# Kernel tuning notes

Hardware: AMD Instinct MI355X
Metric: run time of the kernel (lower is better)

The kernel has to match this reference:

```python
"""Hybrid chunk-causal streaming-encoder trunk with Hymba-style parallel head groups.

Each of DEPTH layers computes
    x = x + 0.5 * SwiGLU_1(RMSNorm(x))
    h = RMSNorm(x);  P = h @ W_in   (one combined projection, columns split among all head groups)
    y = concat_heads[ FoX forgetting-attention heads | RetNet retention heads | chunked gMLP groups ]
    y = per-head RMSNorm(y) * gain ; retention heads additionally gated by swish(g)
    x = x + y @ W_o
    x = x + 0.5 * SwiGLU_2(RMSNorm(x))
and the trunk ends with one RMSNorm.

Inputs : x (BATCH, SEQ, D_MODEL) float32; per-layer parameters stacked on a leading DEPTH axis.
Output : (BATCH, SEQ, D_MODEL)
"""
import jax
import jax.numpy as jnp
from jax import lax
import numpy as np

D_MODEL = 2048
BATCH = 4
SEQ = 4096
DEPTH = 4

CHUNK = 64
HEAD_DIM = 128
N_MIX_HEADS = D_MODEL // HEAD_DIM
FOX_HEADS = N_MIX_HEADS // 2
RET_HEADS = N_MIX_HEADS // 4
GMLP_GROUPS = N_MIX_HEADS - FOX_HEADS - RET_HEADS
FOX_W = FOX_HEADS * HEAD_DIM
RET_W = RET_HEADS * HEAD_DIM
GMLP_W = GMLP_GROUPS * HEAD_DIM
MIX_W = FOX_W + RET_W + GMLP_W
IN_SPLIT_SIZES = (FOX_W, FOX_W, FOX_W, FOX_HEADS, RET_W, RET_W, RET_W, RET_W, GMLP_W, GMLP_W)
IN_COLS = sum(IN_SPLIT_SIZES)
FOX_Q_BLOCK = 128
GMLP_CHUNK = 128
D_FF = ((8 * D_MODEL // 3 + 255) // 256) * 256
ROPE_BASE = 10000.0
RET_GAMMA_BASE = 5.0
EPS = 1e-6


def rmsnorm(x, g):
    x32 = x.astype(jnp.float32)
    y = x32 * lax.rsqrt(jnp.mean(x32 * x32, axis=-1, keepdims=True) + EPS)
    return (y * g.astype(jnp.float32)).astype(x.dtype)


def swiglu(h, w_gate, w_up, w_down):
    return (jax.nn.silu(h @ w_gate) * (h @ w_up)) @ w_down


def rope(x, pos):
    half = x.shape[-1] // 2
    inv_freq = ROPE_BASE ** (-jnp.arange(half, dtype=jnp.float32) / half)
    ang = pos[:, None] * inv_freq[None, :]
    cos = jnp.cos(ang)[None, :, None, :]
    sin = jnp.sin(ang)[None, :, None, :]
    x1, x2 = x[..., :half], x[..., half:]
    return jnp.concatenate([x1 * cos - x2 * sin, x1 * sin + x2 * cos], axis=-1)


def forgetting_attention(q, k, v, log_f):
    S = q.shape[1]
    scale = q.shape[-1] ** -0.5
    c = jnp.transpose(jnp.cumsum(log_f, axis=1), (0, 2, 1))
    outs = []
    for i in range(S // FOX_Q_BLOCK):
        q0, q1 = i * FOX_Q_BLOCK, (i + 1) * FOX_Q_BLOCK
        s = jnp.einsum("bqhd,bkhd->bhqk", q[:, q0:q1], k[:, :q1]) * scale
        s = s + c[:, :, q0:q1, None] - c[:, :, None, :q1]
        causal = jnp.arange(q0, q1)[:, None] >= jnp.arange(q1)[None, :]
        s = jnp.where(causal[None, None], s, -jnp.inf)
        p = jax.nn.softmax(s, axis=-1)
        outs.append(jnp.einsum("bhqk,bkhd->bqhd", p, v[:, :q1]))
    return jnp.concatenate(outs, axis=1)


def retention(q, k, v):
    B, S, H, D = q.shape
    N = S // CHUNK
    log_g = jnp.log1p(-jnp.exp2(-(RET_GAMMA_BASE + jnp.arange(H, dtype=jnp.float32))))
    k = k * (D ** -0.5)
    qc = q.reshape(B, N, CHUNK, H, D)
    kc = k.reshape(B, N, CHUNK, H, D)
    vc = v.reshape(B, N, CHUNK, H, D)
    idx = jnp.arange(CHUNK, dtype=jnp.float32)
    diff = idx[:, None] - idx[None, :]
    decay_mask = jnp.where(diff[None] >= 0, jnp.exp(jnp.maximum(diff, 0.0)[None] * log_g[:, None, None]), 0.0)
    scores = jnp.einsum("bnchd,bnshd->bnhcs", qc, kc) * decay_mask[None, None]
    o_inner = jnp.einsum("bnhcs,bnshe->bnche", scores, vc)
    zeta = jnp.exp((CHUNK - 1 - idx)[:, None] * log_g[None, :])
    kv = jnp.einsum("bnshd,bnshe->nbhde", kc * zeta[None, None, :, :, None], vc)
    chunk_decay = jnp.exp(CHUNK * log_g)[None, :, None, None]

    def step(state, kv_n):
        return state * chunk_decay + kv_n, state

    _, state_prev = lax.scan(step, jnp.zeros((B, H, D, D), jnp.float32), kv)
    xi = jnp.exp((idx + 1.0)[:, None] * log_g[None, :])
    o_cross = jnp.einsum("bnchd,nbhde->bnche", qc, state_prev) * xi[None, None, :, :, None]
    return (o_inner + o_cross).reshape(B, S, H, D)


def chunk_gmlp(u, v, ln_g, ln_b, w_s, b_s):
    B, S, G, Dg = v.shape
    mu = jnp.mean(v, axis=-1, keepdims=True)
    var = jnp.mean(jnp.square(v - mu), axis=-1, keepdims=True)
    v = (v - mu) * lax.rsqrt(var + EPS) * ln_g.reshape(G, Dg) + ln_b.reshape(G, Dg)
    v = v.reshape(B, S // GMLP_CHUNK, GMLP_CHUNK, G, Dg)
    tril = jnp.tril(jnp.ones((GMLP_CHUNK, GMLP_CHUNK), jnp.float32))
    v_mix = jnp.einsum("gts,bnsgc->bntgc", w_s * tril[None], v) + jnp.transpose(b_s)[None, None, :, :, None]
    return u * v_mix.reshape(B, S, G, Dg)


def hybrid_mixer(h, w_in, fox_b_f, gmlp_ln_g, gmlp_ln_b, gmlp_w_s, gmlp_b_s, out_norm, w_out):
    B, S, _ = h.shape
    f32 = jnp.float32
    proj = (h @ w_in).astype(f32)
    splits = np.cumsum(IN_SPLIT_SIZES)[:-1].tolist()
    fq, fk, fv, fz, rq, rk, rv, rg, gu, gv = jnp.split(proj, splits, axis=-1)

    def heads(t):
        return t.reshape(B, S, -1, HEAD_DIM)

    log_f = jax.nn.log_sigmoid(fz + fox_b_f.astype(f32))
    y_a = forgetting_attention(heads(fq), heads(fk), heads(fv), log_f)
    pos = jnp.arange(S, dtype=f32)
    y_b = retention(rope(heads(rq), pos), rope(heads(rk), pos), heads(rv))
    y_c = chunk_gmlp(heads(jax.nn.gelu(gu)), heads(jax.nn.gelu(gv)), gmlp_ln_g.astype(f32),
                     gmlp_ln_b.astype(f32), gmlp_w_s.astype(f32), gmlp_b_s.astype(f32))
    y = jnp.concatenate([y_a, y_b, y_c], axis=2)
    y = y * lax.rsqrt(jnp.mean(y * y, axis=-1, keepdims=True) + EPS) * out_norm.astype(f32).reshape(N_MIX_HEADS, HEAD_DIM)
    y_a, y_b, y_c = jnp.split(y, [FOX_HEADS, FOX_HEADS + RET_HEADS], axis=2)
    y = jnp.concatenate([y_a, y_b * jax.nn.silu(heads(rg)), y_c], axis=2).reshape(B, S, MIX_W)
    return y.astype(h.dtype) @ w_out


def setup_inputs(seed: int = 0) -> dict:
    key = jax.random.key(seed)
    ks = jax.random.split(key, 20)
    f32 = jnp.float32

    def nrm(k, shape, fan_in):
        return jax.random.normal(k, shape, f32) * (fan_in ** -0.5)

    def gain(k, shape):
        return 1.0 + 0.02 * jax.random.normal(k, shape, f32)

    return {
        "x": jax.random.normal(ks[0], (BATCH, SEQ, D_MODEL), f32),
        "ffn1_norm": gain(ks[1], (DEPTH, D_MODEL)),
        "ffn1_w_gate": nrm(ks[2], (DEPTH, D_MODEL, D_FF), D_MODEL),
        "ffn1_w_up": nrm(ks[3], (DEPTH, D_MODEL, D_FF), D_MODEL),
        "ffn1_w_down": nrm(ks[4], (DEPTH, D_FF, D_MODEL), D_FF),
        "mix_norm": gain(ks[5], (DEPTH, D_MODEL)),
        "w_in": nrm(ks[6], (DEPTH, D_MODEL, IN_COLS), D_MODEL),
        "fox_b_f": jax.random.uniform(ks[7], (DEPTH, FOX_HEADS), f32, 1.0, 5.0),
        "gmlp_ln_g": gain(ks[8], (DEPTH, GMLP_W)),
        "gmlp_ln_b": 0.02 * jax.random.normal(ks[9], (DEPTH, GMLP_W), f32),
        "gmlp_w_s": nrm(ks[10], (DEPTH, GMLP_GROUPS, GMLP_CHUNK, GMLP_CHUNK), GMLP_CHUNK),
        "gmlp_b_s": 1.0 + 0.1 * jax.random.normal(ks[11], (DEPTH, GMLP_GROUPS, GMLP_CHUNK), f32),
        "out_norm": gain(ks[12], (DEPTH, MIX_W)),
        "w_out": nrm(ks[13], (DEPTH, MIX_W, D_MODEL), MIX_W),
        "ffn2_norm": gain(ks[14], (DEPTH, D_MODEL)),
        "ffn2_w_gate": nrm(ks[15], (DEPTH, D_MODEL, D_FF), D_MODEL),
        "ffn2_w_up": nrm(ks[16], (DEPTH, D_MODEL, D_FF), D_MODEL),
        "ffn2_w_down": nrm(ks[17], (DEPTH, D_FF, D_MODEL), D_FF),
        "final_norm": gain(ks[18], (D_MODEL,)),
    }


def reference(x, ffn1_norm, ffn1_w_gate, ffn1_w_up, ffn1_w_down, mix_norm, w_in, fox_b_f,
              gmlp_ln_g, gmlp_ln_b, gmlp_w_s, gmlp_b_s, out_norm, w_out, ffn2_norm,
              ffn2_w_gate, ffn2_w_up, ffn2_w_down, final_norm):
    for l in range(DEPTH):
        x = x + 0.5 * swiglu(rmsnorm(x, ffn1_norm[l]), ffn1_w_gate[l], ffn1_w_up[l], ffn1_w_down[l])
        x = x + hybrid_mixer(rmsnorm(x, mix_norm[l]), w_in[l], fox_b_f[l], gmlp_ln_g[l], gmlp_ln_b[l],
                             gmlp_w_s[l], gmlp_b_s[l], out_norm[l], w_out[l])
        x = x + 0.5 * swiglu(rmsnorm(x, ffn2_norm[l]), ffn2_w_gate[l], ffn2_w_up[l], ffn2_w_down[l])
    return rmsnorm(x, final_norm)
```

## Files before the change

### kernel.hip

```cpp
#include <hip/hip_runtime.h>
#include <cstdio>
#include <cstdint>

#ifndef MK_SPLIT
#define MK_SPLIT 0
#endif

#ifndef PROBE_MASK
#define PROBE_MASK 0u
#endif
#ifndef NAIVE_MASK
#define NAIVE_MASK 0
#endif
#ifndef PROBE_NULLEPI
#define PROBE_NULLEPI 0
#endif
#ifndef PROBE_REP
#define PROBE_REP 1
#endif
#define LAS __attribute__((address_space(3)))
#define GAS __attribute__((address_space(1)))
typedef unsigned short bf16_t;
typedef short bf16x8 __attribute__((ext_vector_type(8)));
typedef float f32x4 __attribute__((ext_vector_type(4)));
// ... 642 lines not shown
        const float rs = rsqrtf(wave_sum(a * a + b * b) * (1.0f / 128.0f) + EPS);
        const unsigned gp = *(const unsigned*)(G + t * 128 + 2 * lane);
        *(unsigned*)(Y + (size_t)t * DM + 2 * lane) = pk2(a * rs * bf2f(gp & 0xffffu), b * rs * bf2f(gp >> 16)); }
    __syncthreads();
}
__device__ __forceinline__ void attn_naive(const bf16_t* FQ, const bf16_t* FK, const bf16_t* FV, const float* cum, bf16_t* Y, int gw, int ngw, int lane) {
    const int sub = lane & 3, rl = lane >> 2;
    for (int it = gw; it < 4 * 2048; it += ngw) {
        const int vw = it & 2047, i = it >> 11;
        const int bh = (vw >> 7) + ((i >> 1) << 4), gg = vw & 127, g = (i & 1) ? 255 - gg : gg, t = g * 16 + rl;
        float q[32], o[32];
        { const u32x4* qp = (const u32x4*)(FQ + ((size_t)bh * SEQ + t) * HD + sub * 32);
#pragma unroll
          for (int j = 0; j < 4; ++j) { float f[8]; unpack8(qp[j], f);
#pragma unroll
              for (int k = 0; k < 8; ++k) q[j * 8 + k] = f[k] * 0.08838834764831845f; } }
#pragma unroll
        for (int j = 0; j < 32; ++j) o[j] = 0.f;
        float m = -1e30f, l = 0.f; const float ct = cum[(size_t)bh * SEQ + t];
        const int smax = g * 16 + 15;
        for (int s = 0; s <= smax; ++s) {
            const u32x4* kp = (const u32x4*)(FK + ((size_t)bh * SEQ + s) * HD + sub * 32);
            float d = 0.f;
#pragma unroll
            for (int j = 0; j < 4; ++j) { float f[8]; unpack8(kp[j], f);
#pragma unroll
                for (int k = 0; k < 8; ++k) d += q[j * 8 + k] * f[k]; }
            d += __shfl_xor(d, 1); d += __shfl_xor(d, 2);
            const float logit = d + ct - cum[(size_t)bh * SEQ + s];
            const bool valid = s <= t;
            const float mn = valid ? fmaxf(m, logit) : m;
            const float corr = __expf(m - mn), p = valid ? __expf(logit - mn) : 0.f;
            l = l * corr + p; m = mn;
            const u32x4* vp = (const u32x4*)(FV + ((size_t)bh * SEQ + s) * HD + sub * 32);
#pragma unroll
            for (int j = 0; j < 4; ++j) { float f[8]; unpack8(vp[j], f);
#pragma unroll
                for (int k = 0; k < 8; ++k) o[j * 8 + k] = o[j * 8 + k] * corr + p * f[k]; }
        }
        const float inv = 1.0f / l; float ss = 0.f;
#pragma unroll
        for (int j = 0; j < 32; ++j) { o[j] *= inv; ss += o[j] * o[j]; }
        ss += __shfl_xor(ss, 1); ss += __shfl_xor(ss, 2);
        const float rs = rsqrtf(ss * (1.0f / 128.0f) + EPS);
        const int b = bh >> 3, h = bh & 7;
        bf16_t* yp = Y + ((size_t)(b * SEQ + t)) * DM + h * HD + sub * 32;
#pragma unroll
        for (int j = 0; j < 4; ++j) { u32x4 wv; wv.x = pk2(o[j * 8] * rs, o[j * 8 + 1] * rs); wv.y = pk2(o[j * 8 + 2] * rs, o[j * 8 + 3] * rs); wv.z = pk2(o[j * 8 + 4] * rs, o[j * 8 + 5] * rs); wv.w = pk2(o[j * 8 + 6] * rs, o[j * 8 + 7] * rs);
            *(u32x4*)(yp + j * 8) = wv; }
    }
}


namespace fa {
constexpr int NW = 8, QBLK = 32, KVBLK = 64, QB = 256, D = 128;
constexpr int SHM_V = 16384, SHM_K = 16384;
constexpr int OFF_WS = 2 * SHM_V + 2 * SHM_K;
constexpr int OFF_CS = OFF_WS + NW * 64 * 4;
constexpr int LDS_NEED = OFF_CS + SEQ * 4;
constexpr float C2 = 1.4426950408889634f * 0.08838834764831845f;
constexpr float THR2 = 8.f * 1.4426950408889634f;
typedef float f32x16 __attribute__((ext_vector_type(16)));
typedef short s16x4 __attribute__((ext_vector_type(4)));
typedef LAS char* lptr;
#define KSWZ(row, colB) ((row) * 256 + ((colB) ^ (((row) & 7) << 4)))
#define SBAR() __builtin_amdgcn_sched_barrier(0)
__device__ __forceinline__ int v_st(int k, int c) { const int kk = (k & ~0xC) | ((k & 4) << 1) | ((k & 8) >> 1); return ((kk >> 3) * 4 + (c >> 5)) * 512 + ((kk & 7) * 32 + (c & 31)) * 2; }
__device__ __forceinline__ int v_rd_base(int lane) { return ((lane & 3) << 3) | (((lane >> 2) & 3) << 6) | (((lane >> 4) & 1) << 5) | (((lane >> 5) & 1) << 8); }
constexpr int v_rd_off(int d0, int ks, int half) { return d0 * 512 + ks * 4096 + half * 2048; }
__device__ __forceinline__ int crow(int r, int hi) { return (r & 3) + 8 * (r >> 2) + 4 * hi; }
__device__ __forceinline__ bf16x8 load8(const bf16_t* p) { return *reinterpret_cast<const bf16x8*>(p); }
__device__ __forceinline__ void bias_tile(f32x16& p0, f32x16& p1, const LAS float* cs) {
#pragma unroll
    for (int i = 0; i < 4; ++i) { const f32x4 a = *(const LAS f32x4*)(cs + 8 * i), b = *(const LAS f32x4*)(cs + 32 + 8 * i);
#pragma unroll
        for (int j = 0; j < 4; ++j) { p0[4 * i + j] = fmaf(p0[4 * i + j], C2, a[j]); p1[4 * i + j] = fmaf(p1[4 * i + j], C2, b[j]); } }
}
__device__ __forceinline__ void mask_tile(f32x16& p0, f32x16& p1, int dq) {
    const float NEG = -__builtin_inff();
#pragma unroll
    for (int r = 0; r < 16; ++r) { const int c = (r & 3) + 8 * (r >> 2);
        if (dq - c < 0) p0[r] = NEG;
        if (dq - c - 32 < 0) p1[r] = NEG; }
}
__device__ __forceinline__ void partialSM(f32x16& p0, f32x16& p1, float& m_reg, float& alpha) {
    float pmax = p0[0];
#pragma unroll
    for (int r = 1; r < 16; ++r) pmax = fmaxf(pmax, p0[r]);
#pragma unroll
    for (int r = 0; r < 16; ++r) pmax = fmaxf(pmax, p1[r]);
    { auto rr = __builtin_amdgcn_permlane32_swap(__float_as_uint(pmax), __float_as_uint(pmax), false, false);
      pmax = fmaxf(__uint_as_float(rr[0]), __uint_as_float(rr[1])); }
    float mn;
    if (__builtin_expect(__all(pmax - m_reg <= THR2), 1)) { mn = m_reg; alpha = 1.f; }
    else { mn = fmaxf(m_reg, pmax); alpha = __builtin_amdgcn_exp2f(m_reg - mn); m_reg = mn; }
#pragma unroll
    for (int r = 0; r < 16; ++r) p0[r] = p0[r] - mn;
#pragma unroll
    for (int r = 0; r < 16; ++r) p1[r] = p1[r] - mn;
#pragma unroll
    for (int r = 0; r < 16; ++r) p0[r] = __builtin_amdgcn_exp2f(p0[r]);
}
__device__ __forceinline__ void finishSM(f32x16& p0, f32x16& p1, float alpha, float& l_reg, bf16x8& pa0, bf16x8& pa1, bf16x8& pa2, bf16x8& pa3) {
#pragma unroll
    for (int r = 0; r < 16; ++r) p1[r] = __builtin_amdgcn_exp2f(p1[r]);
    float ps = 0;
#pragma unroll
    for (int r = 0; r < 16; ++r) ps += p0[r];
#pragma unroll
    for (int r = 0; r < 16; ++r) ps += p1[r];
    { auto rr = __builtin_amdgcn_permlane32_swap(__float_as_uint(ps), __float_as_uint(ps), false, false);
      ps = __uint_as_float(rr[0]) + __uint_as_float(rr[1]); }
    l_reg = l_reg * alpha + ps;
#define PK4(P, B_, OUT) do { unsigned a0 = cvt_pk_bf16(P[B_+0], P[B_+1]), a1 = cvt_pk_bf16(P[B_+2], P[B_+3]);                          \
        unsigned b0 = cvt_pk_bf16(P[B_+4], P[B_+5]), b1 = cvt_pk_bf16(P[B_+6], P[B_+7]);                                             \
        auto r0 = __builtin_amdgcn_permlane32_swap(a0, b0, false, false); auto r1 = __builtin_amdgcn_permlane32_swap(a1, b1, false, false); \
        u32x4 w = {r0[0], r1[0], r0[1], r1[1]}; OUT = *reinterpret_cast<bf16x8*>(&w); } while (0)
    PK4(p0, 0, pa0); PK4(p0, 8, pa1); PK4(p1, 0, pa2); PK4(p1, 8, pa3);
#undef PK4
}
template <int KB>
__device__ __forceinline__ void qkt(f32x16& p0, f32x16& p1, lptr K_lds, int r32, int hi, const bf16x8* qr) {
    p0 = f32x16{}; p1 = f32x16{};
    lptr kb[4];
#pragma unroll
    for (int dd = 0; dd < 4; ++dd) kb[dd] = K_lds + KB * SHM_K + KSWZ(r32, (dd * 16 + hi * 8) * 2);
#pragma unroll
    for (int d0 = 0; d0 < 8; ++d0) { lptr a = kb[d0 & 3] + (d0 >> 2) * 128;
        bf16x8 b0 = *reinterpret_cast<const LAS bf16x8*>(a);
        bf16x8 b1 = *reinterpret_cast<const LAS bf16x8*>(a + 32 * 256);
        p0 = __builtin_amdgcn_mfma_f32_32x32x16_bf16(b0, qr[d0], p0, 0, 0, 0);
        p1 = __builtin_amdgcn_mfma_f32_32x32x16_bf16(b1, qr[d0], p1, 0, 0, 0); }
}
template <int VB>
__device__ __forceinline__ void pv_tile(f32x16* o, int vb0, bf16x8 pa0, bf16x8 pa1, bf16x8 pa2, bf16x8 pa3) {
#define TRRD(dst, off) asm volatile("ds_read_b64_tr_b16 %0, %1 offset:%2" : "=&v"(dst) : "v"(vb0), "i"(off) : "memory")
#define PV_D0(d0) do { s16x4 l0, l1, l2, l3, h0, h1, h2, h3; constexpr int b_ = VB * SHM_V + v_rd_off(d0, 0, 0); \
        TRRD(l0, b_); TRRD(h0, b_ + 2048); TRRD(l1, b_ + 4096); TRRD(h1, b_ + 6144); TRRD(l2, b_ + 8192); TRRD(h2, b_ + 10240); TRRD(l3, b_ + 12288); TRRD(h3, b_ + 14336); \
        asm volatile("s_waitcnt lgkmcnt(0)" ::: "memory"); SBAR(); \
        o[d0] = __builtin_amdgcn_mfma_f32_32x32x16_bf16(pa0, (bf16x8){l0[0], l0[1], l0[2], l0[3], h0[0], h0[1], h0[2], h0[3]}, o[d0], 0, 0, 0);   \
        o[d0] = __builtin_amdgcn_mfma_f32_32x32x16_bf16(pa1, (bf16x8){l1[0], l1[1], l1[2], l1[3], h1[0], h1[1], h1[2], h1[3]}, o[d0], 0, 0, 0);   \
        o[d0] = __builtin_amdgcn_mfma_f32_32x32x16_bf16(pa2, (bf16x8){l2[0], l2[1], l2[2], l2[3], h2[0], h2[1], h2[2], h2[3]}, o[d0], 0, 0, 0);   \
        o[d0] = __builtin_amdgcn_mfma_f32_32x32x16_bf16(pa3, (bf16x8){l3[0], l3[1], l3[2], l3[3], h3[0], h3[1], h3[2], h3[3]}, o[d0], 0, 0, 0); } while (0)
    PV_D0(0); PV_D0(1); PV_D0(2); PV_D0(3);
#undef PV_D0
#undef TRRD
}
struct BlockRef { const bf16_t* Q; const bf16_t* K; const bf16_t* V; bf16_t* O; int P0; };
#define ROW(p, k0, rr) ((p) + (size_t)((k0) + (rr)) * D + sc)
#define VMW() asm volatile("s_waitcnt vmcnt(0)" ::: "memory")
#define SLOAD_H(Kp, Vp, k0) do { st_v0 = load8(ROW(Vp, k0, sr)); st_v1 = load8(ROW(Vp, k0, 32 + sr)); st_k0 = load8(ROW(Kp, k0, sr)); st_k1 = load8(ROW(Kp, k0, 32 + sr)); } while (0)
#define SWRITE_H(bf) do { *(LAS bf16x8*)(V_lds + (bf) * SHM_V + vst0) = st_v0; *(LAS bf16x8*)(V_lds + (bf) * SHM_V + vst1) = st_v1; \
                          *(LAS bf16x8*)(K_lds + (bf) * SHM_K + kws) = st_k0; *(LAS bf16x8*)(K_lds + (bf) * SHM_K + kws + 32 * 256) = st_k1; } while (0)
__device__ __forceinline__ void block(const BlockRef& cur, lptr lds, int tid) {
    const int wid = __builtin_amdgcn_readfirstlane(tid >> 6), lane = tid & 63, r32 = lane & 31, hi = lane >> 5;
    const int NT = cur.P0 / KVBLK + 4;
    const int qlo = cur.P0 + wid * QBLK, qm = qlo + r32 - 4 * hi;
    lptr V_lds = lds; lptr K_lds = lds + 2 * SHM_V;
    LAS float* wsc = (LAS float*)(lds + OFF_WS) + wid * 64; LAS float* li_l = wsc; LAS float* al_l = wsc + 32;
    const LAS float* Cs = (const LAS float*)(lds + OFF_CS) + 4 * hi;
    float m_reg = -1e30f, l_reg = 0; f32x16 o[4] = {};
    const int sr = tid >> 4, sc = (tid & 15) * 8, vst0 = v_st(sr, sc), vst1 = v_st(32 + sr, sc), kws = KSWZ(sr, sc * 2);
    const int vb0 = (int)(unsigned)(uintptr_t)V_lds + v_rd_base(lane);
    const bf16_t* Kh = cur.K; const bf16_t* Vh = cur.V;
    bf16x8 qr[8], st_v0, st_v1, st_k0, st_k1;
#pragma unroll
    for (int d0 = 0; d0 < 8; ++d0) qr[d0] = load8(cur.Q + (size_t)(wid * QBLK + r32) * D + d0 * 16 + hi * 8);
    SLOAD_H(Kh, Vh, 0); VMW(); SWRITE_H(0);
    __syncthreads();
#define RESC(a) do { if (__any((a) < 1.f)) { if (hi == 0) al_l[r32] = (a); asm volatile("s_waitcnt lgkmcnt(0)" ::: "memory");              \
                     _Pragma("unroll") for (int d_ = 0; d_ < 4; ++d_) _Pragma("unroll") for (int r = 0; r < 16; ++r) o[d_][r] *= al_l[crow(r, hi)]; } } while (0)
#define KBASE(t) ((t) * KVBLK)
#define MASKT(P0_, P1_, t) do { const int kb_ = KBASE(t); bias_tile(P0_, P1_, Cs + kb_); if (kb_ + KVBLK - 1 > qlo) mask_tile(P0_, P1_, qm - kb_); } while (0)
    f32x16 p0, p1; float al; bf16x8 pa0, pa1, pa2, pa3;
#define TILE_STEP(t, KB) do { \
        if ((t) + 1 < NT) { SLOAD_H(Kh, Vh, KBASE((t) + 1)); } SBAR(); \
        qkt<KB>(p0, p1, K_lds, r32, hi, qr); \
        MASKT(p0, p1, (t)); partialSM(p0, p1, m_reg, al); finishSM(p0, p1, al, l_reg, pa0, pa1, pa2, pa3); RESC(al); SBAR(); \
        pv_tile<KB>(o, vb0, pa0, pa1, pa2, pa3); SBAR(); \
        if ((t) + 1 < NT) { VMW(); SWRITE_H(1 - KB); } \
        __syncthreads(); } while (0)
    for (int t = 0; t < NT; t += 2) { TILE_STEP(t, 0); TILE_STEP(t + 1, 1); }
    if (hi == 0) li_l[r32] = l_reg; asm volatile("s_waitcnt lgkmcnt(0)" ::: "memory");
    bf16_t* Ow = cur.O + (size_t)(wid * QBLK) * DM;
#pragma unroll
    for (int r = 0; r < 16; ++r) { const int orow = crow(r, hi); const float rli = __builtin_amdgcn_rcpf(li_l[orow]);
        float v0 = o[0][r] * rli, v1 = o[1][r] * rli, v2 = o[2][r] * rli, v3 = o[3][r] * rli;
        float ss = (v0 * v0 + v1 * v1) + (v2 * v2 + v3 * v3);
        ss += __shfl_xor(ss, 1); ss += __shfl_xor(ss, 2); ss += __shfl_xor(ss, 4); ss += __shfl_xor(ss, 8); ss += __shfl_xor(ss, 16);
        const float rs = rsqrtf(ss * (1.0f / 128.0f) + EPS);
        v0 *= rs; v1 *= rs; v2 *= rs; v3 *= rs;
        const float n0 = __shfl_xor(v0, 1), n1 = __shfl_xor(v1, 1), n2 = __shfl_xor(v2, 1), n3 = __shfl_xor(v3, 1);
        if ((r32 & 1) == 0) { bf16_t* op = Ow + (size_t)orow * DM + r32;
            *(unsigned*)(op) = cvt_pk_bf16(v0, n0); *(unsigned*)(op + 32) = cvt_pk_bf16(v1, n1); *(unsigned*)(op + 64) = cvt_pk_bf16(v2, n2); *(unsigned*)(op + 96) = cvt_pk_bf16(v3, n3); } }
    __syncthreads();
#undef RESC
#undef KBASE
#undef MASKT
#undef TILE_STEP
}
#undef ROW
#undef VMW
#undef SLOAD_H
#undef SWRITE_H
__device__ __forceinline__ void attn_phase(const bf16_t* FQ, const bf16_t* FK, const bf16_t* FV, const float* cum, bf16_t* Y, lptr lds, int blk, int G, int tid_) {
    for (int it2 = 2 * blk; it2 < 512; it2 += (it2 & 1) ? 2 * G - 1 : 1) {
        const int item = it2 >> 1, pass = it2 & 1; int tid = tid_; asm volatile("" : "+v"(tid));
        const int bh = item >> 3, x = item & 7, b = bh >> 3, h = bh & 7, qb = pass ? 15 - x : x;
        if (pass == 0) {
            __syncthreads();
            LAS float* Cs = (LAS float*)(lds + OFF_CS); const f32x4* cp = (const f32x4*)(cum + (size_t)bh * SEQ);
#pragma unroll
            for (int j = 0; j < 2; ++j) { const f32x4 v = cp[tid + j * NTHREADS]; *(LAS f32x4*)(Cs + 4 * (tid + j * NTHREADS)) = v * (-1.4426950408889634f); }
        }
        const bf16_t* Qh = FQ + (size_t)bh * SEQ * D; const bf16_t* Kh = FK + (size_t)bh * SEQ * D; const bf16_t* Vh = FV + (size_t)bh * SEQ * D;
        bf16_t* Yh = Y + (size_t)b * SEQ * DM + h * D;
        BlockRef br{Qh + (size_t)qb * QB * D, Kh, Vh, Yh + (size_t)qb * QB * DM, qb * QB};
        block(br, lds, tid);
    }
}
#undef KSWZ
#undef SBAR
}


namespace mx {
typedef float f32x16 __attribute__((ext_vector_type(16)));
typedef short s16x4 __attribute__((ext_vector_type(4)));
typedef LAS char* lptr;
using fa::v_st; using fa::v_rd_base; using fa::crow; using fa::load8;
template <int OFF> __device__ __forceinline__ s16x4 trrd(int vb) { s16x4 d; asm volatile("ds_read_b64_tr_b16 %0, %1 offset:%2" : "=&v"(d) : "v"(vb), "i"(OFF) : "memory"); return d; }
#define MX_LWAIT() do { asm volatile("s_waitcnt lgkmcnt(0)" ::: "memory"); __builtin_amdgcn_sched_barrier(0); } while (0)
#define MX_RD(l, h, vb, D0, KS) do { l = mx::trrd<(D0) * 512 + (KS) * 4096>(vb); h = mx::trrd<(D0) * 512 + (KS) * 4096 + 2048>(vb); } while (0)
#define MX_CAT(l, h) ((bf16x8){l[0], l[1], l[2], l[3], h[0], h[1], h[2], h[3]})
#define MX_MFMA(a, b, c) __builtin_amdgcn_mfma_f32_32x32x16_bf16((a), (b), (c), 0, 0, 0)
#define MX_PK4(P, B_, OUT) do { unsigned a0 = cvt_pk_bf16(P[B_+0], P[B_+1]), a1 = cvt_pk_bf16(P[B_+2], P[B_+3]); \
        unsigned b0 = cvt_pk_bf16(P[B_+4], P[B_+5]), b1 = cvt_pk_bf16(P[B_+6], P[B_+7]); \
        auto r0 = __builtin_amdgcn_permlane32_swap(a0, b0, false, false); auto r1 = __builtin_amdgcn_permlane32_swap(a1, b1, false, false); \
        u32x4 w = {r0[0], r1[0], r0[1], r1[1]}; OUT = *reinterpret_cast<bf16x8*>(&w); } while (0)
__device__ __forceinline__ bf16x8 scale8(const bf16x8 v, float z) {
    const u32x4 w = *reinterpret_cast<const u32x4*>(&v); float f[8]; unpack8(w, f);
    u32x4 o; o.x = cvt_pk_bf16(f[0] * z, f[1] * z); o.y = cvt_pk_bf16(f[2] * z, f[3] * z); o.z = cvt_pk_bf16(f[4] * z, f[5] * z); o.w = cvt_pk_bf16(f[6] * z, f[7] * z);
    return *reinterpret_cast<const bf16x8*>(&o);
}
__device__ __forceinline__ void retkv_phase(const bf16_t* RK, const bf16_t* RV, float* kvT, lptr lds, int blk, int G, int tid_) {
    for (int unit = blk; unit < 16 * 64; unit += G) {
        int tid = tid_; asm volatile("" : "+v"(tid));
        const int wid = __builtin_amdgcn_readfirstlane(tid >> 6), lane = tid & 63, r32 = lane & 31, hi = lane >> 5;
        const int bhr = unit >> 6, n = unit & 63; const float l2g = ret_log2g(bhr & 3);
        const size_t rowbase = (size_t)bhr * SEQ + n * 64;
        __syncthreads();
        { const int sr = tid >> 4, sc = (tid & 15) * 8;
#pragma unroll
          for (int j = 0; j < 2; ++j) { const int rr = sr + 32 * j;
              const bf16x8 k8 = load8(RK + (rowbase + rr) * HD + sc), v8 = load8(RV + (rowbase + rr) * HD + sc);
              *(LAS bf16x8*)(lds + v_st(rr, sc)) = scale8(k8, exp2f((float)(63 - rr) * l2g));
              *(LAS bf16x8*)(lds + 16384 + v_st(rr, sc)) = v8; } }
        __syncthreads();
        const int eb = wid & 3, db0 = 2 * (wid >> 2);
        const int vbK = (int)(unsigned)(uintptr_t)lds + v_rd_base(lane) + db0 * 512, vbV = (int)(unsigned)(uintptr_t)lds + 16384 + v_rd_base(lane) + eb * 512;
        f32x16 c0 = {}, c1 = {};
#define KV_STEP(KS) do { s16x4 al, ah, b0l, b0h, b1l, b1h; MX_RD(al, ah, vbV, 0, KS); MX_RD(b0l, b0h, vbK, 0, KS); MX_RD(b1l, b1h, vbK, 1, KS); MX_LWAIT(); \
            c0 = MX_MFMA(MX_CAT(al, ah), MX_CAT(b0l, b0h), c0); c1 = MX_MFMA(MX_CAT(al, ah), MX_CAT(b1l, b1h), c1); } while (0)
        KV_STEP(0); KV_STEP(1); KV_STEP(2); KV_STEP(3);
#undef KV_STEP
        float* op = kvT + ((size_t)unit << 14) + 32 * db0 + r32;
#pragma unroll
        for (int r = 0; r < 16; ++r) { const int e = 32 * eb + crow(r, hi); op[e * 128] = c0[r]; op[e * 128 + 32] = c1[r]; }
    }
}
__device__ __forceinline__ void retscan_phase(const float* kvT, bf16_t* ST, int blk, int G, int tid) {
    for (int i = blk * NTHREADS + tid; i < 16 * 128 * 64; i += G * NTHREADS) {
        const int bhr = i >> 13, rem2 = (i & 8191) * 2; const float cd = exp2f(64.0f * ret_log2g(bhr & 3));
        float s0 = 0.f, s1 = 0.f;
#pragma unroll 8
        for (int n = 0; n < 64; ++n) { const size_t o = ((size_t)(bhr * 64 + n) << 14) + rem2; const f32x2 kv = *(const f32x2*)(kvT + o);
            *(unsigned*)(ST + o) = cvt_pk_bf16(s0, s1); s0 = s0 * cd + kv.x; s1 = s1 * cd + kv.y; }
    }
}
__device__ __forceinline__ void retout_phase(const bf16_t* RQ, const bf16_t* RK, const bf16_t* RV, const bf16_t* RG, const bf16_t* ST, bf16_t* Y, lptr lds, int blk, int G, int tid_) {
    for (int unit = blk; unit < 256; unit += G) {
        int tid = tid_; asm volatile("" : "+v"(tid));
        const int wid = __builtin_amdgcn_readfirstlane(tid >> 6), lane = tid & 63, r32 = lane & 31, hi = lane >> 5;
        const int ci = wid >> 1, tb = wid & 1, bhr = unit >> 4, n = (unit & 15) * 4 + ci, hr = bhr & 3, b = bhr >> 2;
        const float l2g = ret_log2g(hr);
        const size_t rowbase = (size_t)bhr * SEQ + n * 64;
        __syncthreads();
        { const int l128 = tb * 64 + lane, row = l128 >> 1, half = l128 & 1; const bf16_t* vp = RV + (rowbase + row) * HD + half * 64;
          bf16x8 v[8];
#pragma unroll
          for (int j = 0; j < 8; ++j) v[j] = load8(vp + 8 * j);
#pragma unroll
          for (int j = 0; j < 8; ++j) *(LAS bf16x8*)(lds + ci * 16384 + v_st(row, half * 64 + 8 * j)) = v[j]; }
        bf16x8 qf[8];
#pragma unroll
        for (int ks = 0; ks < 8; ++ks) qf[ks] = load8(RQ + (rowbase + 32 * tb + r32) * HD + 16 * ks + 8 * hi);
        __syncthreads();
        f32x16 p0 = {}, p1 = {};
#pragma unroll
        for (int ks = 0; ks < 8; ++ks) { const bf16x8 k0 = load8(RK + (rowbase + r32) * HD + 16 * ks + 8 * hi); p0 = MX_MFMA(k0, qf[ks], p0); }
        if (tb) {
#pragma unroll
            for (int ks = 0; ks < 8; ++ks) { const bf16x8 k1 = load8(RK + (rowbase + 32 + r32) * HD + 16 * ks + 8 * hi); p1 = MX_MFMA(k1, qf[ks], p1); } }
        const int t = 32 * tb + r32;
#pragma unroll
        for (int r = 0; r < 16; ++r) { const int d0 = t - crow(r, hi), d1 = d0 - 32;
            p0[r] = d0 >= 0 ? p0[r] * exp2f((float)d0 * l2g) : 0.f; p1[r] = d1 >= 0 ? p1[r] * exp2f((float)d1 * l2g) : 0.f; }
        bf16x8 pa0, pa1, pa2, pa3;
        MX_PK4(p0, 0, pa0); MX_PK4(p0, 8, pa1); MX_PK4(p1, 0, pa2); MX_PK4(p1, 8, pa3);
        f32x16 o[4] = {};
        const bf16_t* stp = ST + ((size_t)(bhr * 64 + n) << 14) + (size_t)r32 * HD + 8 * hi;
#pragma unroll
        for (int eb = 0; eb < 4; ++eb)
#pragma unroll
            for (int ks = 0; ks < 8; ++ks) { const bf16x8 sf = load8(stp + eb * 32 * HD + 16 * ks); o[eb] = MX_MFMA(qf[ks], sf, o[eb]); }
#pragma unroll
        for (int r = 0; r < 16; ++r) { const float xi = exp2f((float)(32 * tb + crow(r, hi) + 1) * l2g);
#pragma unroll
            for (int eb = 0; eb < 4; ++eb) o[eb][r] *= xi; }
        const int vb = (int)(unsigned)(uintptr_t)lds + ci * 16384 + v_rd_base(lane);
#define RO_STEP(EB) do { s16x4 l0, h0, l1, h1; MX_RD(l0, h0, vb, EB, 0); MX_RD(l1, h1, vb, EB, 1); MX_LWAIT(); \
            o[EB] = MX_MFMA(pa0, MX_CAT(l0, h0), o[EB]); o[EB] = MX_MFMA(pa1, MX_CAT(l1, h1), o[EB]); \
            if (tb) { s16x4 l2, h2, l3, h3; MX_RD(l2, h2, vb, EB, 2); MX_RD(l3, h3, vb, EB, 3); MX_LWAIT(); \
                o[EB] = MX_MFMA(pa2, MX_CAT(l2, h2), o[EB]); o[EB] = MX_MFMA(pa3, MX_CAT(l3, h3), o[EB]); } } while (0)
        RO_STEP(0); RO_STEP(1); RO_STEP(2); RO_STEP(3);
#undef RO_STEP
        const bf16_t* gp = RG + (rowbase + 32 * tb) * HD + r32; bf16_t* yp = Y + ((size_t)(b * SEQ + n * 64 + 32 * tb)) * DM + 1024 + hr * HD + r32;
#pragma unroll
        for (int r = 0; r < 16; ++r) { const int tr = crow(r, hi);
            float v0 = o[0][r], v1 = o[1][r], v2 = o[2][r], v3 = o[3][r];
            float ss = (v0 * v0 + v1 * v1) + (v2 * v2 + v3 * v3);
            ss += __shfl_xor(ss, 1); ss += __shfl_xor(ss, 2); ss += __shfl_xor(ss, 4); ss += __shfl_xor(ss, 8); ss += __shfl_xor(ss, 16);
            const float rs = rsqrtf(ss * (1.0f / 128.0f) + EPS);
            v0 *= rs * bf2f(gp[tr * HD]); v1 *= rs * bf2f(gp[tr * HD + 32]); v2 *= rs * bf2f(gp[tr * HD + 64]); v3 *= rs * bf2f(gp[tr * HD + 96]);
            const float n0 = __shfl_xor(v0, 1), n1 = __shfl_xor(v1, 1), n2 = __shfl_xor(v2, 1), n3 = __shfl_xor(v3, 1);
            if ((r32 & 1) == 0) { bf16_t* op = yp + (size_t)tr * DM;
                *(unsigned*)(op) = cvt_pk_bf16(v0, n0); *(unsigned*)(op + 32) = cvt_pk_bf16(v1, n1); *(unsigned*)(op + 64) = cvt_pk_bf16(v2, n2); *(unsigned*)(op + 96) = cvt_pk_bf16(v3, n3); } }
    }
}
__device__ __forceinline__ void gmlp_phase(const bf16_t* GU, const bf16_t* GV, const float* lng, const float* lnb, const float* wsp, const float* bsp, bf16_t* Y, lptr lds, int blk, int G, int tid_) {
    for (int pu = blk; pu < 256; pu += G) {
        int tid = tid_; asm volatile("" : "+v"(tid));
        const int wid = __builtin_amdgcn_readfirstlane(tid >> 6), lane = tid & 63, r32 = lane & 31, hi = lane >> 5;
        const int ui = wid >> 2, tb = wid & 3, unit = 2 * pu + ui, g = unit & 3, n = (unit >> 2) & 31, b = unit >> 7;
        const size_t ro = ((size_t)(b * GMG + g) * SEQ + n * 128) * HD;
        __syncthreads();
        {
            const int l256 = tb * 64 + lane, ch = l256 & 15, rsub = l256 >> 4;
            float gg[8], bb[8];
#pragma unroll
            for (int j = 0; j < 8; ++j) { gg[j] = lng[g * 128 + 8 * ch + j]; bb[j] = lnb[g * 128 + 8 * ch + j]; }
#pragma unroll 2
            for (int ps = 0; ps < 8; ++ps) { const int row = ps * 16 + rsub;
// ... 208 lines not shown
```

Baseline: 10.99 ms.

## Software-pipeline FoX attention loop to overlap QK^T with previous tile's PV

```diff
diff --git a/kernel.hip b/kernel.hip
--- a/kernel.hip
+++ b/kernel.hip
@@ -818,6 +818,8 @@
 #define SLOAD_H(Kp, Vp, k0) do { st_v0 = load8(ROW(Vp, k0, sr)); st_v1 = load8(ROW(Vp, k0, 32 + sr)); st_k0 = load8(ROW(Kp, k0, sr)); st_k1 = load8(ROW(Kp, k0, 32 + sr)); } while (0)
 #define SWRITE_H(bf) do { *(LAS bf16x8*)(V_lds + (bf) * SHM_V + vst0) = st_v0; *(LAS bf16x8*)(V_lds + (bf) * SHM_V + vst1) = st_v1; \
                           *(LAS bf16x8*)(K_lds + (bf) * SHM_K + kws) = st_k0; *(LAS bf16x8*)(K_lds + (bf) * SHM_K + kws + 32 * 256) = st_k1; } while (0)
+#define SWRITE_HK(bf) do { *(LAS bf16x8*)(K_lds + (bf) * SHM_K + kws) = st_k0; *(LAS bf16x8*)(K_lds + (bf) * SHM_K + kws + 32 * 256) = st_k1; } while (0)
+#define SWRITE_HV(bf) do { *(LAS bf16x8*)(V_lds + (bf) * SHM_V + vst0) = st_v0; *(LAS bf16x8*)(V_lds + (bf) * SHM_V + vst1) = st_v1; } while (0)
 __device__ __forceinline__ void block(const BlockRef& cur, lptr lds, int tid) {
     const int wid = __builtin_amdgcn_readfirstlane(tid >> 6), lane = tid & 63, r32 = lane & 31, hi = lane >> 5;
     const int NT = cur.P0 / KVBLK + 4;
@@ -833,20 +835,34 @@
 #pragma unroll
     for (int d0 = 0; d0 < 8; ++d0) qr[d0] = load8(cur.Q + (size_t)(wid * QBLK + r32) * D + d0 * 16 + hi * 8);
     SLOAD_H(Kh, Vh, 0); VMW(); SWRITE_H(0);
+    SLOAD_H(Kh, Vh, KVBLK);
     __syncthreads();
 #define RESC(a) do { if (__any((a) < 1.f)) { if (hi == 0) al_l[r32] = (a); asm volatile("s_waitcnt lgkmcnt(0)" ::: "memory");              \
                      _Pragma("unroll") for (int d_ = 0; d_ < 4; ++d_) _Pragma("unroll") for (int r = 0; r < 16; ++r) o[d_][r] *= al_l[crow(r, hi)]; } } while (0)
 #define KBASE(t) ((t) * KVBLK)
 #define MASKT(P0_, P1_, t) do { const int kb_ = KBASE(t); bias_tile(P0_, P1_, Cs + kb_); if (kb_ + KVBLK - 1 > qlo) mask_tile(P0_, P1_, qm - kb_); } while (0)
-    f32x16 p0, p1; float al; bf16x8 pa0, pa1, pa2, pa3;
-#define TILE_STEP(t, KB) do { \
-        if ((t) + 1 < NT) { SLOAD_H(Kh, Vh, KBASE((t) + 1)); } SBAR(); \
-        qkt<KB>(p0, p1, K_lds, r32, hi, qr); \
-        MASKT(p0, p1, (t)); partialSM(p0, p1, m_reg, al); finishSM(p0, p1, al, l_reg, pa0, pa1, pa2, pa3); RESC(al); SBAR(); \
-        pv_tile<KB>(o, vb0, pa0, pa1, pa2, pa3); SBAR(); \
-        if ((t) + 1 < NT) { VMW(); SWRITE_H(1 - KB); } \
-        __syncthreads(); } while (0)
-    for (int t = 0; t < NT; t += 2) { TILE_STEP(t, 0); TILE_STEP(t + 1, 1); }
+    f32x16 pA0, pA1, pB0, pB1; float alA, alB; bf16x8 pa0, pa1, pa2, pa3;
+    SBAR(); qkt<0>(pA0, pA1, K_lds, r32, hi, qr);
+    MASKT(pA0, pA1, 0); partialSM(pA0, pA1, m_reg, alA);
+    VMW(); SWRITE_H(1);
+    __syncthreads();
+#define HALF_STEP(PX0, PX1, alX, PY0, PY1, alY, t, KB, VB, SB) do {                                                      \
+        SBAR(); qkt<KB>(PX0, PX1, K_lds, r32, hi, qr);                                             \
+        finishSM(PY0, PY1, alY, l_reg, pa0, pa1, pa2, pa3); SBAR();                                                           \
+        if ((t) + 1 < NT) { SLOAD_H(Kh, Vh, KBASE((t) + 1)); SBAR(); }                                               \
+        pv_tile<VB>(o, vb0, pa0, pa1, pa2, pa3); MASKT(PX0, PX1, (t)); partialSM(PX0, PX1, m_reg, alX);                                        \
+        __syncthreads();                                                                                                      \
+        if ((t) + 1 < NT) { VMW(); SWRITE_H(SB); }                                                                          \
+        RESC(alX); __syncthreads(); } while (0)
+    for (int t = 1; t + 1 < NT; t += 2) {
+        HALF_STEP(pB0, pB1, alB, pA0, pA1, alA, t, 1, 0, 0);
+        HALF_STEP(pA0, pA1, alA, pB0, pB1, alB, t + 1, 0, 1, 1);
+    }
+    SBAR(); qkt<1>(pB0, pB1, K_lds, r32, hi, qr); SBAR();
+    finishSM(pA0, pA1, alA, l_reg, pa0, pa1, pa2, pa3); SBAR();
+    pv_tile<0>(o, vb0, pa0, pa1, pa2, pa3);
+    MASKT(pB0, pB1, NT - 1); partialSM(pB0, pB1, m_reg, alB); RESC(alB);
+    finishSM(pB0, pB1, alB, l_reg, pa0, pa1, pa2, pa3); SBAR(); pv_tile<1>(o, vb0, pa0, pa1, pa2, pa3);
     if (hi == 0) li_l[r32] = l_reg; asm volatile("s_waitcnt lgkmcnt(0)" ::: "memory");
     bf16_t* Ow = cur.O + (size_t)(wid * QBLK) * DM;
 #pragma unroll
@@ -863,8 +879,10 @@
 #undef RESC
 #undef KBASE
 #undef MASKT
-#undef TILE_STEP
-}
+#undef HALF_STEP
+}
+#undef SWRITE_HK
+#undef SWRITE_HV
 #undef ROW
 #undef VMW
 #undef SLOAD_H
```

Measured after the change: 10.93 ms. No clear change (-0.5%).
